# Optimization experiments

Hardware: AMD Instinct MI355X
Metric: run time of the kernel (lower is better)

The kernel has to match this reference:

```python
"""Hybrid streaming encoder trunk: one inference step for two request groups sharing weights.

Each of DEPTH layers:
  xn = RMSNorm(x)
  z  = xn @ W_in   (single combined projection; columns partitioned into
       [u_A | v_A | B | C | h | gate_A | gate_B])
  Mixer A (gMLP spatial gating, 128-position chunks, GMLP_GROUPS head groups):
       u, v = GELU(u_A), LayerNorm(GELU(v_A));  a = u * (tril(W_s[g]) v + b_s[g])
  Mixer B (short gated convolution): bconv = B * causal_depthwise_conv3(C * h)
  merge: m = sigmoid(gate_A) * (a @ W_pA) + sigmoid(gate_B) * (bconv @ W_pB)
  x = x + m @ W_o
  x = x + SwiGLU(RMSNorm(x))
Final RMSNorm.

Inputs:
  x_prompt   (BATCH, SEQ, D_MODEL)         first SEQ frames of new streams (positions 0..SEQ-1)
  x_sample   (DEC_BATCH, DEC_SEQ, D_MODEL) next frames of running streams (positions PAST_LEN..)
  state_conv (DEPTH, DEC_BATCH, CONV_WIDTH-1, WIDTH_B)  last 2 conv-input rows (C*h) per layer
  weights (see setup_inputs)
Outputs (tuple):
  y_prompt          (BATCH, SEQ, D_MODEL)
  y_sample          (DEC_BATCH, DEC_SEQ, D_MODEL)
  new_conv_prompt   (DEPTH, BATCH, CONV_WIDTH-1, WIDTH_B)       conv state left by the prompt group
  new_conv_sample   (DEPTH, DEC_BATCH, CONV_WIDTH-1, WIDTH_B)   updated conv state of the sample group
  new_gmlp_v_sample (DEPTH, DEC_BATCH, DEC_SEQ, WIDTH_A)        v rows of the new (partial) gMLP chunk
"""
import jax, jax.numpy as jnp
from jax import lax
import numpy as np

D_MODEL = 1024
BATCH = 32
SEQ = 2048
DEPTH = 4
DEC_BATCH = 32
DEC_SEQ = 32

GMLP_CHUNK = 128
GMLP_GROUPS = 8
WIDTH_A = D_MODEL
GMLP_HEAD = WIDTH_A // GMLP_GROUPS
WIDTH_B = D_MODEL
CONV_WIDTH = 3
D_FF = ((8 * D_MODEL // 3 + 255) // 256) * 256
EPS = 1e-6
SPLITS = (WIDTH_A, WIDTH_A, WIDTH_B, WIDTH_B, WIDTH_B, D_MODEL, D_MODEL)
IN_COLS = sum(SPLITS)
SPLIT_IDX = tuple(int(i) for i in np.cumsum(SPLITS)[:-1])


def rmsnorm(x, g):
    xf = x.astype(jnp.float32)
    r = lax.rsqrt(jnp.mean(xf * xf, axis=-1, keepdims=True) + EPS)
    return (xf * r).astype(x.dtype) * g


def layernorm(x, g, b):
    xf = x.astype(jnp.float32)
    mu = jnp.mean(xf, axis=-1, keepdims=True)
    var = jnp.mean(jnp.square(xf - mu), axis=-1, keepdims=True)
    return ((xf - mu) * lax.rsqrt(var + EPS)).astype(x.dtype) * g + b


def spatial_gate(v, w_s, b_s):
    """Causal per-group position mixing inside 128-position chunks.
    v: (B, L, WIDTH_A), chunks start at position 0 of v. w_s: (G, 128, 128), b_s: (G, 128)."""
    bsz, L, _ = v.shape
    n_chunks = -(-L // GMLP_CHUNK)
    pad = n_chunks * GMLP_CHUNK - L
    vp = jnp.pad(v, ((0, 0), (0, pad), (0, 0)))
    vr = vp.reshape(bsz, n_chunks, GMLP_CHUNK, GMLP_GROUPS, GMLP_HEAD)
    mask = jnp.tril(jnp.ones((GMLP_CHUNK, GMLP_CHUNK), dtype=bool))
    ws = jnp.where(mask[None], w_s, jnp.zeros_like(w_s))
    out = jnp.einsum('gij,bcjgd->bcigd', ws, vr) + b_s.T[None, None, :, :, None]
    return out.reshape(bsz, n_chunks * GMLP_CHUNK, WIDTH_A)[:, :L]


def mixer(xn, conv_prev, w_in, ln_g, ln_b, w_s, b_s, conv_w, w_pa, w_pb, w_o):
    """xn: (B, L, D); conv_prev: (B, 2, WIDTH_B). Returns (out, new conv rows, v rows)."""
    z = xn @ w_in
    u_a, v_a, bg, cg, hh, ga, gb = jnp.split(z, SPLIT_IDX, axis=-1)
    u = jax.nn.gelu(u_a, approximate=False)
    v = layernorm(jax.nn.gelu(v_a, approximate=False), ln_g, ln_b)
    a = u * spatial_gate(v, w_s, b_s)
    L = xn.shape[1]
    xc = jnp.concatenate([conv_prev, cg * hh], axis=1)
    conv = conv_w[0] * xc[:, :L] + conv_w[1] * xc[:, 1:L + 1] + conv_w[2] * xc[:, 2:]
    bconv = bg * conv
    m = jax.nn.sigmoid(ga) * (a @ w_pa) + jax.nn.sigmoid(gb) * (bconv @ w_pb)
    return m @ w_o, xc[:, -(CONV_WIDTH - 1):], v


def swiglu(x, w_gate, w_up, w_down):
    return (jax.nn.silu(x @ w_gate) * (x @ w_up)) @ w_down


def trunk(x, conv_states, norm_mix, w_in, ln_g, ln_b, w_s, b_s, conv_w,
          w_pa, w_pb, w_o, norm_ffn, w_gate, w_up, w_down, norm_final):
    new_conv, new_v = [], []
    for l in range(DEPTH):
        mo, c_new, v_rows = mixer(rmsnorm(x, norm_mix[l]), conv_states[l], w_in[l], ln_g[l], ln_b[l],
                                  w_s[l], b_s[l], conv_w[l], w_pa[l], w_pb[l], w_o[l])
        x = x + mo
        x = x + swiglu(rmsnorm(x, norm_ffn[l]), w_gate[l], w_up[l], w_down[l])
        new_conv.append(c_new)
        new_v.append(v_rows)
    return rmsnorm(x, norm_final), jnp.stack(new_conv), jnp.stack(new_v)


def setup_inputs(seed: int = 0) -> dict:
    key = jax.random.key(seed)
    ks = jax.random.split(key, 20)
    f32 = jnp.float32
    def nrm(k, shape, scale):
        return jax.random.normal(k, shape, f32) * scale
    return {
        "x_prompt": nrm(ks[0], (BATCH, SEQ, D_MODEL), 1.0),
        "x_sample": nrm(ks[1], (DEC_BATCH, DEC_SEQ, D_MODEL), 1.0),
        "state_conv": nrm(ks[2], (DEPTH, DEC_BATCH, CONV_WIDTH - 1, WIDTH_B), 1.0),
        "norm_mix": 1.0 + nrm(ks[3], (DEPTH, D_MODEL), 0.02),
        "w_in": nrm(ks[4], (DEPTH, D_MODEL, IN_COLS), D_MODEL ** -0.5),
        "gmlp_ln_g": 1.0 + nrm(ks[5], (DEPTH, WIDTH_A), 0.02),
        "gmlp_ln_b": nrm(ks[6], (DEPTH, WIDTH_A), 0.02),
        "w_s": nrm(ks[7], (DEPTH, GMLP_GROUPS, GMLP_CHUNK, GMLP_CHUNK), GMLP_CHUNK ** -0.5),
        "b_s": 1.0 + nrm(ks[8], (DEPTH, GMLP_GROUPS, GMLP_CHUNK), 0.02),
        "conv_w": nrm(ks[9], (DEPTH, CONV_WIDTH, WIDTH_B), CONV_WIDTH ** -0.5),
        "w_pa": nrm(ks[10], (DEPTH, WIDTH_A, D_MODEL), WIDTH_A ** -0.5),
        "w_pb": nrm(ks[11], (DEPTH, WIDTH_B, D_MODEL), WIDTH_B ** -0.5),
        "w_o": nrm(ks[12], (DEPTH, D_MODEL, D_MODEL), 0.5 * D_MODEL ** -0.5),
        "norm_ffn": 1.0 + nrm(ks[13], (DEPTH, D_MODEL), 0.02),
        "w_gate": nrm(ks[14], (DEPTH, D_MODEL, D_FF), D_MODEL ** -0.5),
        "w_up": nrm(ks[15], (DEPTH, D_MODEL, D_FF), D_MODEL ** -0.5),
        "w_down": nrm(ks[16], (DEPTH, D_FF, D_MODEL), 0.5 * D_FF ** -0.5),
        "norm_final": 1.0 + nrm(ks[17], (D_MODEL,), 0.02),
    }


def reference(x_prompt, x_sample, state_conv, norm_mix, w_in, gmlp_ln_g, gmlp_ln_b, w_s, b_s,
              conv_w, w_pa, w_pb, w_o, norm_ffn, w_gate, w_up, w_down, norm_final):
    params = (norm_mix, w_in, gmlp_ln_g, gmlp_ln_b, w_s, b_s, conv_w,
              w_pa, w_pb, w_o, norm_ffn, w_gate, w_up, w_down, norm_final)
    zero_conv = jnp.zeros((DEPTH, x_prompt.shape[0], CONV_WIDTH - 1, WIDTH_B), dtype=x_prompt.dtype)
    y_prompt, new_conv_prompt, _ = trunk(x_prompt, zero_conv, *params)
    y_sample, new_conv_sample, new_gmlp_v_sample = trunk(x_sample, state_conv, *params)
    return (y_prompt, y_sample, new_conv_prompt, new_conv_sample, new_gmlp_v_sample)
```

## Files before the change

### kernel.hip

```cpp
#include <hip/hip_runtime.h>
#include <hip/hip_cooperative_groups.h>
#include <cstdio>
#include <cstdint>
namespace cg = cooperative_groups;

#ifndef PHASE_MASK
#define PHASE_MASK 511
#endif
#ifndef PROBE_DUP
#define PROBE_DUP 0
#endif
#ifndef MK_MULTI
#define MK_MULTI 0
#endif

constexpr int MP = 65536, MS = 1024, MT = MP + MS, DM = 1024, NL = 4, DFF = 2816, NIN = 7168;
constexpr float EPS = 1e-6f;
constexpr size_t OUT_YS = (size_t)MP * DM, OUT_NCP = OUT_YS + (size_t)MS * DM, OUT_NCS = OUT_NCP + (size_t)NL * 32 * 2 * DM, OUT_V = OUT_NCS + (size_t)NL * 32 * 2 * DM;
constexpr size_t OUT_TOTAL = OUT_V + (size_t)NL * 32 * 32 * DM;

constexpr size_t MiB = (size_t)1 << 20;
constexpr size_t WS_SSQM = 0, WS_SSQF = 5 * MiB, WS_LNS = 10 * MiB;
constexpr size_t WS_CTL = 20 * MiB, CTL_BYTES = 16384;
constexpr size_t WS_W = 24 * MiB;
// ... 7 lines not shown
static_assert(WS_W + NL * LW_BYTES <= WS_XB, "weights overflow");

namespace pg8 {
#define PG8_LAS __attribute__((address_space(3)))
typedef unsigned short bf16_t;
typedef short bf16x8 __attribute__((ext_vector_type(8)));
typedef float f32x4 __attribute__((ext_vector_type(4)));
typedef float f32x2 __attribute__((ext_vector_type(2)));
typedef unsigned u32x4 __attribute__((ext_vector_type(4)));
typedef unsigned u32x2 __attribute__((ext_vector_type(2)));
constexpr int BM = 256, BK = 64, HALF = 128, HTB = HALF * BK * 2, STAGE_BYTES = 8 * HTB, NXCD = 8, WGM = 8;

__host__ __device__ __forceinline__ int lds_byte(int r, int c) { const int st = (r >> 4) * 2 + (c >> 5), rr = r & 15, cc = c & 31, ob = rr * 64 + cc * 2; return st * 1024 + (ob ^ (((ob >> 9) & 1) << 5)); }
__host__ __device__ __forceinline__ void stage_rc(int b, int& R, int& C) { const int st = b / 1024, sb = b % 1024, swz = sb ^ (((sb >> 9) & 1) << 5); R = (st >> 1) * 16 + swz / 64; C = (st & 1) * 32 + (swz % 64) / 2; }
__host__ __device__ __forceinline__ int perm32(int rho) { const int n = rho >> 4, i = rho & 15; return 8 * (i >> 2) + 4 * n + (i & 3); }

struct Unit { int pm, pn; };
struct Gemm { const bf16_t* A; const bf16_t* Bt; int M, N, K, lda, asplit_pn, asplit_off; };

struct StaticOrder {
    int nM, nN, nwg, G, c;
    __host__ __device__ void init(int M, int N, int G_, int c_) { nM = M / BM; nN = N / BM; nwg = nM * nN; G = G_; c = c_; }
    __host__ __device__ bool next(int i, Unit& u) const {
        const long L = (long)i * G + c; if (L >= nwg) return false;
        int wgid = (int)L; { const int q = nwg / NXCD, r = nwg % NXCD, xcd = wgid % NXCD, off = wgid / NXCD; wgid = (xcd < r ? xcd * (q + 1) : r * (q + 1) + (xcd - r) * q) + off; }
        const int nig = WGM * nN, gid = wgid / nig, fm = gid * WGM, gsz = (nM - fm) < WGM ? (nM - fm) : WGM;
        u.pm = fm + ((wgid % nig) % gsz); u.pn = (wgid % nig) / gsz; return true;
    }
    __device__ __forceinline__ void a_ready(const Unit&) const {}
    __device__ __forceinline__ void done(const Unit&) const {}
};

__device__ __forceinline__ unsigned cvt_pk_bf16(float lo, float hi) { unsigned r; asm volatile("v_cvt_pk_bf16_f32 %0, %1, %2" : "=v"(r) : "v"(lo), "v"(hi)); return r; }
__device__ __forceinline__ float bf_lo(unsigned w) { return __uint_as_float(w << 16); }
__device__ __forceinline__ float bf_hi(unsigned w) { return __uint_as_float(w & 0xffff0000u); }
__device__ __forceinline__ f32x2 gelu_pk(f32x2 v) {
    const f32x2 av = __builtin_elementwise_abs(v), d = av * 0.2316418882f + 1.0f;
    f32x2 t; t.x = __builtin_amdgcn_rcpf(d.x); t.y = __builtin_amdgcn_rcpf(d.y);
    f32x2 q = t * 0.5307027145f + (-0.7265760135f); q = q * t + 0.7107068705f; q = q * t + (-0.142248368f); q = q * t + 0.127414796f; q = q * t;
    const f32x2 s = (v * v) * (-0.72134752044f);
    f32x2 e; e.x = __builtin_amdgcn_exp2f(s.x); e.y = __builtin_amdgcn_exp2f(s.y);
    const f32x2 m = v * (q * e), r = v - m;
    f32x2 o; o.x = v.x < 0.f ? m.x : r.x; o.y = v.y < 0.f ? m.y : r.y; return o;
}
__device__ __forceinline__ f32x4 gelu4(f32x4 v) { const f32x2 a = gelu_pk((f32x2){v[0], v[1]}), b = gelu_pk((f32x2){v[2], v[3]}); return (f32x4){a.x, a.y, b.x, b.y}; }
__device__ __forceinline__ float sigmoidf_(float x) { return __builtin_amdgcn_rcpf(1.0f + __builtin_amdgcn_exp2f(x * -1.44269504f)); }
__device__ __forceinline__ f32x4 sigmoid4(f32x4 v) { return (f32x4){sigmoidf_(v[0]), sigmoidf_(v[1]), sigmoidf_(v[2]), sigmoidf_(v[3])}; }
__device__ __forceinline__ u32x4 pack8(f32x4 v0, f32x4 v1) { u32x4 w; w.x = cvt_pk_bf16(v0[0], v0[1]); w.y = cvt_pk_bf16(v0[2], v0[3]); w.z = cvt_pk_bf16(v1[0], v1[1]); w.w = cvt_pk_bf16(v1[2], v1[3]); return w; }
__device__ __forceinline__ float rstd_of(const float* slots, int row) { const f32x4* s = (const f32x4*)(slots + (size_t)row * 16); const f32x4 t = (s[0] + s[1]) + (s[2] + s[3]);
    return __builtin_amdgcn_rsqf(((t[0] + t[1]) + (t[2] + t[3])) * (1.0f / 1024.0f) + EPS); }

__device__ __forceinline__ void wave_rstd(const float* slots, int rowbase, int lane, int fr, float (&rs)[2][4]) {
    float val[2];
#pragma unroll
    for (int ai = 0; ai < 2; ++ai) { const f32x4* s = (const f32x4*)(slots + (size_t)(rowbase + ai * HALF + lane) * 16); const f32x4 t = (s[0] + s[1]) + (s[2] + s[3]);
        val[ai] = __builtin_amdgcn_rsqf(((t[0] + t[1]) + (t[2] + t[3])) * (1.0f / 1024.0f) + EPS); }
#pragma unroll
    for (int ai = 0; ai < 2; ++ai)
#pragma unroll
        for (int m = 0; m < 4; ++m) rs[ai][m] = __shfl(val[ai], m * 16 + fr);
}
__device__ __forceinline__ f32x4 unpk_lo(u32x4 w) { return (f32x4){bf_lo(w[0]), bf_hi(w[0]), bf_lo(w[1]), bf_hi(w[1])}; }
__device__ __forceinline__ f32x4 unpk_hi(u32x4 w) { return (f32x4){bf_lo(w[2]), bf_hi(w[2]), bf_lo(w[3]), bf_hi(w[3])}; }

struct EpiA {
    static constexpr bool PERM = true, AFTER_DRAIN = false;
    bf16_t* AB; bf16_t* GV; bf16_t* CH; const float* ssq; float* lns;
    __device__ __forceinline__ void operator()(const f32x4 (&acc)[2][2][4][2], const Unit& u, int wr, int wc, int fr, int fq) const {
        const int row0 = u.pm * BM + wr * 64 + fr, cw = wc * 32 + 8 * fq, pn = u.pn;
        float rsv[2][4]; wave_rstd(ssq, u.pm * BM + wr * 64, fr + 16 * fq, fr, rsv);
        if (pn < 4) {
#pragma unroll
            for (int ai = 0; ai < 2; ++ai)
#pragma unroll
                for (int m = 0; m < 4; ++m) { const int row = row0 + ai * HALF + m * 16; const float rs = rsv[ai][m]; bf16_t* rowp = AB + (size_t)row * 2048 + pn * 256 + cw;
#pragma unroll
                    for (int bj = 0; bj < 2; ++bj) *(u32x4*)(rowp + bj * HALF) = pack8(gelu4(acc[ai][bj][m][0] * rs), gelu4(acc[ai][bj][m][1] * rs)); }
        } else if (pn < 8) {
#pragma unroll
            for (int ai = 0; ai < 2; ++ai)
#pragma unroll
                for (int m = 0; m < 4; ++m) { const int row = row0 + ai * HALF + m * 16; const float rs = rsv[ai][m]; bf16_t* rowp = GV + (size_t)row * 1024 + (pn - 4) * 256 + cw;
                    float s = 0.f, q = 0.f;
#pragma unroll
                    for (int bj = 0; bj < 2; ++bj) { const u32x4 w = pack8(gelu4(acc[ai][bj][m][0] * rs), gelu4(acc[ai][bj][m][1] * rs)); *(u32x4*)(rowp + bj * HALF) = w;
#pragma unroll
                        for (int e = 0; e < 4; ++e) { const float a = bf_lo(w[e]), b = bf_hi(w[e]); s += a + b; q += a * a + b * b; } }
                    s += __shfl_xor(s, 16); s += __shfl_xor(s, 32); q += __shfl_xor(q, 16); q += __shfl_xor(q, 32);
                    if (fq == 0) *(f32x2*)(lns + ((size_t)row * 16 + (pn - 4) * 4 + wc) * 2) = (f32x2){s, q}; }
        } else if (pn < 12) {
#pragma unroll
            for (int ai = 0; ai < 2; ++ai)
#pragma unroll
                for (int m = 0; m < 4; ++m) { const int row = row0 + ai * HALF + m * 16; const float rs = rsv[ai][m]; bf16_t* rowp = AB + (size_t)row * 2048 + 1024 + (pn - 8) * 256 + cw;
#pragma unroll
                    for (int bj = 0; bj < 2; ++bj) *(u32x4*)(rowp + bj * HALF) = pack8(acc[ai][bj][m][0] * rs, acc[ai][bj][m][1] * rs); }
        } else {
#pragma unroll
            for (int ai = 0; ai < 2; ++ai)
#pragma unroll
                for (int m = 0; m < 4; ++m) { const int row = row0 + ai * HALF + m * 16; const float rs = rsv[ai][m]; const float rs2 = rs * rs;
                    *(u32x4*)(CH + (size_t)row * 1024 + (pn - 12) * 128 + cw) = pack8(acc[ai][0][m][0] * acc[ai][1][m][0] * rs2, acc[ai][0][m][1] * acc[ai][1][m][1] * rs2); }
        }
    }
};
struct EpiC {
    static constexpr bool PERM = true, AFTER_DRAIN = false;
    bf16_t* T;
    __device__ __forceinline__ void operator()(const f32x4 (&acc)[2][2][4][2], const Unit& u, int wr, int wc, int fr, int fq) const {
        const int row0 = u.pm * BM + wr * 64 + fr, cw = u.pn * 256 + wc * 32 + 8 * fq;
#pragma unroll
        for (int ai = 0; ai < 2; ++ai)
#pragma unroll
            for (int m = 0; m < 4; ++m) { bf16_t* rowp = T + (size_t)(row0 + ai * HALF + m * 16) * 2048 + cw;
#pragma unroll
                for (int bj = 0; bj < 2; ++bj) *(u32x4*)(rowp + bj * HALF) = pack8(acc[ai][bj][m][0], acc[ai][bj][m][1]); }
    }
};
struct EpiD {
    static constexpr bool PERM = true, AFTER_DRAIN = false;
    const bf16_t* T; bf16_t* MM; const float* ssq;
    __device__ __forceinline__ void operator()(const f32x4 (&acc)[2][2][4][2], const Unit& u, int wr, int wc, int fr, int fq) const {
        const int row0 = u.pm * BM + wr * 64 + fr, cw = u.pn * 128 + wc * 32 + 8 * fq;
        float rsv[2][4]; wave_rstd(ssq, u.pm * BM + wr * 64, fr + 16 * fq, fr, rsv);
#pragma unroll
        for (int ai = 0; ai < 2; ++ai) {
            u32x4 tt[4][2];
#pragma unroll
            for (int m = 0; m < 4; ++m) { const bf16_t* tp = T + (size_t)(row0 + ai * HALF + m * 16) * 2048 + cw; tt[m][0] = *(const u32x4*)tp; tt[m][1] = *(const u32x4*)(tp + 1024); }
#pragma unroll
            for (int m = 0; m < 4; ++m) { const int row = row0 + ai * HALF + m * 16; const float rs = rsv[ai][m];
                const u32x4 t1 = tt[m][0], t2 = tt[m][1];
                const f32x4 a0 = sigmoid4(acc[ai][0][m][0] * rs), a1 = sigmoid4(acc[ai][0][m][1] * rs), b0 = sigmoid4(acc[ai][1][m][0] * rs), b1 = sigmoid4(acc[ai][1][m][1] * rs);
                const f32x4 p0 = {bf_lo(t1[0]), bf_hi(t1[0]), bf_lo(t1[1]), bf_hi(t1[1])}, p1 = {bf_lo(t1[2]), bf_hi(t1[2]), bf_lo(t1[3]), bf_hi(t1[3])};
                const f32x4 q0 = {bf_lo(t2[0]), bf_hi(t2[0]), bf_lo(t2[1]), bf_hi(t2[1])}, q1 = {bf_lo(t2[2]), bf_hi(t2[2]), bf_lo(t2[3]), bf_hi(t2[3])};
                *(u32x4*)(MM + (size_t)row * 1024 + cw) = pack8(a0 * p0 + b0 * q0, a1 * p1 + b1 * q1); }
            asm volatile("" ::: "memory");
        }
    }
};
struct EpiRes {
    static constexpr bool PERM = true, AFTER_DRAIN = false;
    bf16_t* xb; float* ssq;
    __device__ __forceinline__ void operator()(const f32x4 (&acc)[2][2][4][2], const Unit& u, int wr, int wc, int fr, int fq) const {
        const int row0 = u.pm * BM + wr * 64 + fr, cw = u.pn * BM + wc * 32 + 8 * fq;
#pragma unroll
        for (int ai = 0; ai < 2; ++ai) {
            u32x4 xo[4][2];
#pragma unroll
            for (int m = 0; m < 4; ++m)
#pragma unroll
                for (int bj = 0; bj < 2; ++bj) xo[m][bj] = *(const u32x4*)(xb + (size_t)(row0 + ai * HALF + m * 16) * DM + cw + bj * HALF);
#pragma unroll
            for (int m = 0; m < 4; ++m) { const int row = row0 + ai * HALF + m * 16; float q = 0.f;
#pragma unroll
                for (int bj = 0; bj < 2; ++bj) { const u32x4 w = pack8(acc[ai][bj][m][0] + unpk_lo(xo[m][bj]), acc[ai][bj][m][1] + unpk_hi(xo[m][bj]));
                    *(u32x4*)(xb + (size_t)row * DM + cw + bj * HALF) = w;
#pragma unroll
                    for (int e = 0; e < 4; ++e) { const float a = bf_lo(w[e]), b = bf_hi(w[e]); q += a * a + b * b; } }
                q += __shfl_xor(q, 16); q += __shfl_xor(q, 32);
                if (fq == 0) ssq[(size_t)row * 16 + u.pn * 4 + wc] = q; }
            asm volatile("" ::: "memory");
        }
    }
};
struct EpiF {
    static constexpr bool PERM = true, AFTER_DRAIN = false;
    bf16_t* H; const float* ssq;
    __device__ __forceinline__ void operator()(const f32x4 (&acc)[2][2][4][2], const Unit& u, int wr, int wc, int fr, int fq) const {
        const int row0 = u.pm * BM + wr * 64 + fr, cw = u.pn * 128 + wc * 32 + 8 * fq;
        float rsv[2][4]; wave_rstd(ssq, u.pm * BM + wr * 64, fr + 16 * fq, fr, rsv);
#pragma unroll
        for (int ai = 0; ai < 2; ++ai)
#pragma unroll
            for (int m = 0; m < 4; ++m) { const int row = row0 + ai * HALF + m * 16; const float rs = rsv[ai][m];
                const f32x4 g0 = acc[ai][0][m][0] * rs, g1 = acc[ai][0][m][1] * rs, u0 = acc[ai][1][m][0] * rs, u1 = acc[ai][1][m][1] * rs;
                *(u32x4*)(H + (size_t)row * DFF + cw) = pack8(g0 * sigmoid4(g0) * u0, g1 * sigmoid4(g1) * u1); }
    }
};

template <class Epi, class Sched>
__device__ __forceinline__ void gemm_phase(PG8_LAS unsigned char* lds, const Gemm g, const Sched& S, const Epi& E) {
    int tid = threadIdx.x; asm volatile("" : "+v"(tid));
    const int wid = __builtin_amdgcn_readfirstlane(tid >> 6), lane = tid & 63, wr = wid >> 2, wc = wid & 3, fr = lane & 15, fq = lane >> 4;
    const int K = g.K, nt = K / BK, lda = g.lda;
    unsigned voffA[2], voffB[2];
#pragma unroll
    for (int i = 0; i < 2; ++i) { int R, C; stage_rc(tid * 16 + i * 8192, R, C); const int Rb = Epi::PERM ? ((R & ~31) + perm32(R & 31)) : R;
        voffA[i] = (unsigned)(R * lda + C) * 2u; voffB[i] = (unsigned)(Rb * K + C) * 2u; }
    const size_t kstep = (size_t)(BK * 2);
    const size_t hstepA = (size_t)HALF * lda * 2, hstepB = (size_t)HALF * K * 2;
    const size_t tstepA = 2 * hstepA, tstepB = 2 * hstepB;
    const unsigned ldsw = (unsigned)wid * 1024u;
    const int aoff = lds_byte(wr * 64 + fr, fq * 8), boff = lds_byte(wc * 32 + fr, fq * 8);
#define PG8_SA(b, h) (((b) * 2 + (h)) * HTB)
#define PG8_SB(b, h) ((4 + (b) * 2 + (h)) * HTB)
#define PG8_STAGE(bufoff, gbase, voff) do { _Pragma("unroll") for (int _i = 0; _i < 2; ++_i) \
        __builtin_amdgcn_global_load_lds((const unsigned*)((const char*)(gbase) + (voff)[_i]), (PG8_LAS unsigned*)(lds + (bufoff) + ldsw + _i * 8192), 16, 0, 0); } while (0)
#define PG8_LDA(dst, b, h) do { _Pragma("unroll") for (int m = 0; m < 4; ++m) _Pragma("unroll") for (int k = 0; k < 2; ++k) dst[m][k] = *(const PG8_LAS bf16x8*)(lds + PG8_SA(b, h) + aoff + m * 2048 + k * 1024); } while (0)
#define PG8_LDB(dst, b, h) do { _Pragma("unroll") for (int n = 0; n < 2; ++n) _Pragma("unroll") for (int k = 0; k < 2; ++k) dst[n][k] = *(const PG8_LAS bf16x8*)(lds + PG8_SB(b, h) + boff + n * 2048 + k * 1024); } while (0)
#define PG8_MMA(ai, bj, At, Bt) do { __builtin_amdgcn_s_setprio(1); _Pragma("unroll") for (int m = 0; m < 4; ++m) _Pragma("unroll") for (int n = 0; n < 2; ++n) _Pragma("unroll") for (int k = 0; k < 2; ++k) \
        acc[ai][bj][m][n] = __builtin_amdgcn_mfma_f32_16x16x32_bf16(Bt[n][k], At[m][k], acc[ai][bj][m][n], 0, 0, 0); __builtin_amdgcn_s_setprio(0); } while (0)
#define PG8_WAIT_V(n) asm volatile("s_waitcnt vmcnt(" #n ")" ::: "memory")
#define PG8_WAIT_L(n) asm volatile("s_waitcnt lgkmcnt(" #n ")" ::: "memory")
#define PG8_BAR __builtin_amdgcn_s_barrier()
#define PG8_SCHED __builtin_amdgcn_sched_barrier(0)
#define PG8_APTR(u) ((const char*)g.A + (size_t)(u).pm * tstepA + (((u).pn >= g.asplit_pn) ? (size_t)g.asplit_off * 2 : (size_t)0))
    Unit cur, nxt; int ui = 0;
    if (!S.next(0, cur)) return;
    f32x4 acc[2][2][4][2];
#pragma unroll
    for (int a = 0; a < 2; ++a)
#pragma unroll
        for (int b = 0; b < 2; ++b)
#pragma unroll
            for (int m = 0; m < 4; ++m)
#pragma unroll
                for (int n = 0; n < 2; ++n) acc[a][b][m][n] = (f32x4){0.f, 0.f, 0.f, 0.f};
    bf16x8 At[4][2], B0[2][2], B1[2][2];
    const char* cA = PG8_APTR(cur); const char* cB = (const char*)g.Bt + (size_t)cur.pn * tstepB;
    S.a_ready(cur);
    PG8_STAGE(PG8_SB(0, 0), cB, voffB); PG8_STAGE(PG8_SA(0, 0), cA, voffA); PG8_STAGE(PG8_SB(0, 1), cB + hstepB, voffB); PG8_STAGE(PG8_SA(0, 1), cA + hstepA, voffA);
    if (wr == 1) PG8_BAR;
    PG8_WAIT_V(4); PG8_BAR;
    PG8_STAGE(PG8_SB(1, 0), cB + kstep, voffB); PG8_STAGE(PG8_SA(1, 0), cA + kstep, voffA); PG8_STAGE(PG8_SB(1, 1), cB + hstepB + kstep, voffB);
    PG8_WAIT_V(6); PG8_BAR;
    for (;;) {
        const bool has_next = S.next(ui + 1, nxt);
        const char* nA = has_next ? PG8_APTR(nxt) : cA; const char* nB = has_next ? (const char*)g.Bt + (size_t)nxt.pn * tstepB : cB;
        for (int t = 0; t < nt; t += 2) {
            const bool last = (t == nt - 2);
            const char* a1 = cA + (size_t)(t + 1) * kstep;
            const char* a2 = last ? nA : cA + (size_t)(t + 2) * kstep; const char* b2 = last ? nB : cB + (size_t)(t + 2) * kstep;
            const char* a3 = a2 + kstep; const char* b3 = b2 + kstep;
            if (last && has_next) S.a_ready(nxt);
            PG8_LDB(B0, 0, 0); PG8_SCHED; PG8_LDA(At, 0, 0); PG8_STAGE(PG8_SA(1, 1), a1 + hstepA, voffA);
            PG8_WAIT_L(8); PG8_BAR; PG8_WAIT_L(0); PG8_MMA(0, 0, At, B0); PG8_BAR; PG8_SCHED;
            PG8_LDB(B1, 0, 1); PG8_STAGE(PG8_SB(0, 0), b2, voffB);
            PG8_BAR; PG8_WAIT_L(0); PG8_MMA(0, 1, At, B1); PG8_BAR;
            PG8_LDA(At, 0, 1); PG8_STAGE(PG8_SA(0, 0), a2, voffA);
            PG8_BAR; PG8_WAIT_L(0); PG8_MMA(1, 0, At, B0); PG8_BAR; PG8_SCHED;
            PG8_STAGE(PG8_SB(0, 1), b2 + hstepB, voffB);
            PG8_WAIT_V(6); PG8_BAR; PG8_MMA(1, 1, At, B1); PG8_BAR;
            PG8_LDB(B0, 1, 0); PG8_SCHED; PG8_LDA(At, 1, 0); PG8_STAGE(PG8_SA(0, 1), a2 + hstepA, voffA);
            PG8_WAIT_L(8); PG8_BAR; PG8_WAIT_L(0); PG8_MMA(0, 0, At, B0); PG8_BAR; PG8_SCHED;
            PG8_LDB(B1, 1, 1); PG8_STAGE(PG8_SB(1, 0), b3, voffB);
            PG8_BAR; PG8_WAIT_L(0); PG8_MMA(0, 1, At, B1); PG8_BAR;
            PG8_LDA(At, 1, 1); PG8_STAGE(PG8_SA(1, 0), a3, voffA);
            PG8_BAR; PG8_WAIT_L(0); PG8_MMA(1, 0, At, B0); PG8_BAR; PG8_SCHED;
            PG8_STAGE(PG8_SB(1, 1), b3 + hstepB, voffB);
            PG8_WAIT_V(6); PG8_BAR; PG8_MMA(1, 1, At, B1); PG8_BAR;
        }
        E(acc, cur, wr, wc, fr, fq); S.done(cur);
        if (!has_next) break;
#pragma unroll
        for (int a = 0; a < 2; ++a)
#pragma unroll
            for (int b = 0; b < 2; ++b)
#pragma unroll
                for (int m = 0; m < 4; ++m)
#pragma unroll
                    for (int n = 0; n < 2; ++n) acc[a][b][m][n] = (f32x4){0.f, 0.f, 0.f, 0.f};
        cur = nxt; cA = nA; cB = nB; ++ui;
    }
    PG8_WAIT_V(0);
    if (wr == 0) PG8_BAR;
    PG8_BAR;
#undef PG8_APTR
#undef PG8_SA
#undef PG8_SB
#undef PG8_STAGE
#undef PG8_LDA
#undef PG8_LDB
#undef PG8_MMA
#undef PG8_WAIT_V
#undef PG8_WAIT_L
#undef PG8_BAR
#undef PG8_SCHED
}
}

using pg8::bf16_t; using pg8::f32x4; using pg8::u32x4; using pg8::u32x2; using pg8::bf16x8;
using pg8::cvt_pk_bf16; using pg8::bf_lo; using pg8::bf_hi;

struct Params {
    const float* x_prompt; const float* x_sample; const float* state_conv; const float* norm_mix; const float* w_in; const float* ln_g; const float* ln_b;
    const float* w_s; const float* b_s; const float* conv_w; const float* w_pa; const float* w_pb; const float* w_o; const float* norm_ffn;
    const float* w_gate; const float* w_up; const float* w_down; const float* norm_final;
    float* out; unsigned char* ws; int ph_lo, ph_hi;
};
constexpr int LDS_BYTES = pg8::STAGE_BYTES + 256;
constexpr int NPHASE = 2 + 7 * NL;

__device__ __forceinline__ void transpose_tile(const float* __restrict__ src, int ld, int k0, int col0, const float* __restrict__ scale, bf16_t* __restrict__ dst, int K, float* t, int tid) {
    const int r = tid >> 4, c4 = tid & 15;
#pragma unroll
    for (int pass = 0; pass < 2; ++pass) { const int k = r + 32 * pass; const f32x4 v = *(const f32x4*)(src + (size_t)(k0 + k) * ld + col0 + 4 * c4); const float s = scale ? scale[k0 + k] : 1.0f;
        t[k * 65 + 4 * c4 + 0] = v[0] * s; t[k * 65 + 4 * c4 + 1] = v[1] * s; t[k * 65 + 4 * c4 + 2] = v[2] * s; t[k * 65 + 4 * c4 + 3] = v[3] * s; }
    __syncthreads();
    const int n = tid >> 3, kc = tid & 7; u32x4 w;
    w.x = cvt_pk_bf16(t[(8 * kc + 0) * 65 + n], t[(8 * kc + 1) * 65 + n]); w.y = cvt_pk_bf16(t[(8 * kc + 2) * 65 + n], t[(8 * kc + 3) * 65 + n]);
    w.z = cvt_pk_bf16(t[(8 * kc + 4) * 65 + n], t[(8 * kc + 5) * 65 + n]); w.w = cvt_pk_bf16(t[(8 * kc + 6) * 65 + n], t[(8 * kc + 7) * 65 + n]);
    *(u32x4*)(dst + (size_t)n * K + k0 + 8 * kc) = w;
    __syncthreads();
// ... 10 lines not shown
        if (r < IT_WIN) { const int ntile = r >> 4, kt = r & 15, n0 = ntile * 64; int col;
            if (n0 < 3072) col = n0; else if (n0 < 5120) { const int t = n0 - 3072; col = ((t & 128) ? 4096 : 3072) + (t >> 8) * 128 + (t & 127); } else { const int t = n0 - 5120; col = ((t & 128) ? 6144 : 5120) + (t >> 8) * 128 + (t & 127); }
            transpose_tile(p.w_in + (size_t)l * DM * NIN, NIN, kt * 64, col, p.norm_mix + l * DM, (bf16_t*)(lw + LW_WIN) + (size_t)n0 * DM, DM, ldsf, tid); continue; }
        r -= IT_WIN;
        if (r < IT_WPAB) { const int ntile = r >> 4, kt = r & 15, n0 = ntile * 64;
            const float* src = (n0 < 1024) ? p.w_pa + (size_t)l * DM * DM : p.w_pb + (size_t)l * DM * DM;
            transpose_tile(src, DM, kt * 64, n0 & 1023, nullptr, (bf16_t*)(lw + LW_WPAB) + (size_t)n0 * DM, DM, ldsf, tid); continue; }
        r -= IT_WPAB;
        if (r < IT_WO) { const int ntile = r >> 4, kt = r & 15, n0 = ntile * 64;
            transpose_tile(p.w_o + (size_t)l * DM * DM, DM, kt * 64, n0, nullptr, (bf16_t*)(lw + LW_WO) + (size_t)n0 * DM, DM, ldsf, tid); continue; }
        r -= IT_WO;
        if (r < IT_WGU) { const int ntile = r >> 4, kt = r & 15, n0 = ntile * 64;
            const float* src = ((n0 & 128) ? p.w_up : p.w_gate) + (size_t)l * DM * DFF; const int col = (n0 >> 8) * 128 + (n0 & 127);
            transpose_tile(src, DFF, kt * 64, col, p.norm_ffn + l * DM, (bf16_t*)(lw + LW_WGU) + (size_t)n0 * DM, DM, ldsf, tid); continue; }
        r -= IT_WGU;
        { const int ntile = r / (DFF / 64), kt = r % (DFF / 64), n0 = ntile * 64;
            transpose_tile(p.w_down + (size_t)l * DFF * DM, DM, kt * 64, n0, nullptr, (bf16_t*)(lw + LW_WD) + (size_t)n0 * DFF, DFF, ldsf, tid); }
    }
    for (int i = b * 512 + tid; i < NL * 8 * 128 * 128; i += G * 512) {
        const int l = i >> 17, rem = i & 131071, ii = (rem >> 7) & 127, jj = rem & 127;
        const float* wsrc = p.w_s + (size_t)(i - rem);
        const int grp = rem >> 14;
        unsigned char* lw = ws + WS_W + (size_t)l * LW_BYTES;
        const float vp = (jj <= ii) ? p.w_s[i] : 0.f;
        const float vs = ((ii >> 5) == (jj >> 5) && (jj & 31) <= (ii & 31)) ? wsrc[grp * 16384 + (ii & 31) * 128 + (jj & 31)] : 0.f;
        ((bf16_t*)(lw + LW_WSP))[rem] = (bf16_t)(cvt_pk_bf16(vp, 0.f) & 0xffffu);
        ((bf16_t*)(lw + LW_WSS))[rem] = (bf16_t)(cvt_pk_bf16(vs, 0.f) & 0xffffu);
    }
    { const int wave = tid >> 6, lane = tid & 63; bf16_t* xb = (bf16_t*)(ws + WS_XB);
      for (int row = b * 8 + wave; row < MT; row += G * 8) {
          const float* xr = (row < MP) ? p.x_prompt + (size_t)row * DM : p.x_sample + (size_t)(row - MP) * DM; float q = 0.f;
#pragma unroll
          for (int j = 0; j < 4; ++j) { const f32x4 v = *(const f32x4*)(xr + 4 * (lane + 64 * j)); q += (v[0] * v[0] + v[1] * v[1]) + (v[2] * v[2] + v[3] * v[3]);
              u32x2 w; w.x = cvt_pk_bf16(v[0], v[1]); w.y = cvt_pk_bf16(v[2], v[3]); *(u32x2*)(xb + (size_t)row * DM + 4 * (lane + 64 * j)) = w; }
#pragma unroll
          for (int o = 32; o >= 1; o >>= 1) q += __shfl_xor(q, o);
          if (lane < 4) ((f32x4*)(ssqm + (size_t)row * 16))[lane] = (f32x4){lane == 0 ? q : 0.f, 0.f, 0.f, 0.f};
      } }
}

constexpr int VT_PITCH = 136;
__device__ __forceinline__ void gate_conv_phase(const Params& p, int l, unsigned char* lds) {
    unsigned char* ws = p.ws;
    const float* lns = (const float*)(ws + WS_LNS);
    bf16_t* AB = (bf16_t*)(ws + WS_AB); const bf16_t* GV = (const bf16_t*)(ws + WS_GV); const bf16_t* CH = (const bf16_t*)(ws + WS_CH);
    const unsigned char* lw = ws + WS_W + (size_t)l * LW_BYTES;
    bf16_t* vT = (bf16_t*)lds;
    float* mr = (float*)(lds + 128 * VT_PITCH * 2);
    int tid = threadIdx.x; asm volatile("" : "+v"(tid));
    const int lane = tid & 63, w = tid >> 6, fr = lane & 15, fq = lane >> 4;
    const int jg = tid >> 5, cq = tid & 31;
    const int ci = tid & 15;
    const int nks = (w >> 1) + 1;
    for (int item = blockIdx.x; item < (MT / 128) * 8; item += gridDim.x) {
        const int ct = item >> 3, g = item & 7, row0 = ct * 128, c0 = g * 128; const bool smp = ct >= MP / 128;
        const f32x4 lg = *(const f32x4*)(p.ln_g + l * DM + c0 + 4 * cq), lb = *(const f32x4*)(p.ln_b + l * DM + c0 + 4 * cq);
        const bf16_t* Wsrc = (const bf16_t*)(lw + (smp ? LW_WSS : LW_WSP)) + g * 16384 + (16 * w + fr) * 128 + 8 * fq;
        bf16x8 wf[4];
#pragma unroll
        for (int ks = 0; ks < 4; ++ks) wf[ks] = *(const bf16x8*)(Wsrc + 32 * ks);
        const int irow = 16 * w + fr; const float bs = p.b_s[(l * 8 + g) * 128 + (smp ? (irow & 31) : irow)];
        const float* cwp = p.conv_w + (size_t)l * 3 * DM + c0 + 8 * ci;
        const f32x4 w0a = *(const f32x4*)(cwp), w0b = *(const f32x4*)(cwp + 4), w1a = *(const f32x4*)(cwp + DM), w1b = *(const f32x4*)(cwp + DM + 4), w2a = *(const f32x4*)(cwp + 2 * DM), w2b = *(const f32x4*)(cwp + 2 * DM + 4);
        const f32x4* sl = (const f32x4*)(lns + (size_t)(row0 + (tid >> 2)) * 32 + (tid & 3) * 8);
        const f32x4 sl0 = sl[0], sl1 = sl[1];
        u32x2 gv[8];
#pragma unroll
        for (int jj = 0; jj < 8; ++jj) gv[jj] = *(const u32x2*)(GV + (size_t)(row0 + 8 * jg + jj) * DM + c0 + 4 * cq);
        bf16_t* rowp = AB + (size_t)(row0 + irow) * 2048 + c0 + 8 * fq;
        u32x4 uu[4];
#pragma unroll
        for (int pp = 0; pp < 4; ++pp) uu[pp] = *(const u32x4*)(rowp + 32 * pp);
        { float sm = (sl0[0] + sl0[2]) + (sl1[0] + sl1[2]), sq = (sl0[1] + sl0[3]) + (sl1[1] + sl1[3]);
          sm += __shfl_xor(sm, 1); sq += __shfl_xor(sq, 1); sm += __shfl_xor(sm, 2); sq += __shfl_xor(sq, 2);
          if ((tid & 3) == 0) { const float mean = sm * (1.0f / 1024.0f), var = sq * (1.0f / 1024.0f) - mean * mean; mr[2 * (tid >> 2)] = mean; mr[2 * (tid >> 2) + 1] = __builtin_amdgcn_rsqf(fmaxf(var, 0.f) + EPS); } }
        __syncthreads();
        { float v[8][4];
#pragma unroll
          for (int jj = 0; jj < 8; ++jj) { const float mean = mr[2 * (8 * jg + jj)], rstd = mr[2 * (8 * jg + jj) + 1];
              v[jj][0] = (bf_lo(gv[jj].x) - mean) * rstd * lg[0] + lb[0]; v[jj][1] = (bf_hi(gv[jj].x) - mean) * rstd * lg[1] + lb[1];
              v[jj][2] = (bf_lo(gv[jj].y) - mean) * rstd * lg[2] + lb[2]; v[jj][3] = (bf_hi(gv[jj].y) - mean) * rstd * lg[3] + lb[3];
              if (smp) *(f32x4*)(p.out + OUT_V + ((size_t)l * MS + (row0 + 8 * jg + jj - MP)) * DM + c0 + 4 * cq) = (f32x4){v[jj][0], v[jj][1], v[jj][2], v[jj][3]}; }
#pragma unroll
          for (int e = 0; e < 4; ++e) { u32x4 wv; wv.x = cvt_pk_bf16(v[0][e], v[1][e]); wv.y = cvt_pk_bf16(v[2][e], v[3][e]); wv.z = cvt_pk_bf16(v[4][e], v[5][e]); wv.w = cvt_pk_bf16(v[6][e], v[7][e]);
              *(u32x4*)(vT + (4 * cq + e) * VT_PITCH + 8 * jg) = wv; } }
        u32x4 ch0[4], ch1[4], ch2[4], bg[4];
#pragma unroll
        for (int vv = 0; vv < 4; ++vv) { const int i = (tid >> 4) + 32 * vv, row = row0 + i, c = c0 + 8 * ci; const int pos = smp ? ((row - MP) & 31) : (row & 2047);
            const u32x4 z4 = {0u, 0u, 0u, 0u};
            ch0[vv] = *(const u32x4*)(CH + (size_t)row * DM + c);
            ch1[vv] = (pos >= 1) ? *(const u32x4*)(CH + (size_t)(row - 1) * DM + c) : z4;
            ch2[vv] = (pos >= 2) ? *(const u32x4*)(CH + (size_t)(row - 2) * DM + c) : z4;
            bg[vv] = *(const u32x4*)(AB + (size_t)row * 2048 + 1024 + c); }
        __syncthreads();
        { f32x4 acc[8];
#pragma unroll
          for (int dt = 0; dt < 8; ++dt) acc[dt] = (f32x4){0.f, 0.f, 0.f, 0.f};
#pragma unroll
          for (int ks = 0; ks < 4; ++ks) if (ks < nks) {
#pragma unroll
              for (int dt = 0; dt < 8; ++dt) { const int d = 32 * (dt >> 1) + 8 * (fr >> 2) + 4 * (dt & 1) + (fr & 3);
                  const bf16x8 vf = *(const bf16x8*)(vT + d * VT_PITCH + 32 * ks + 8 * fq);
                  acc[dt] = __builtin_amdgcn_mfma_f32_16x16x32_bf16(vf, wf[ks], acc[dt], 0, 0, 0); } }
#pragma unroll
          for (int pp = 0; pp < 4; ++pp) { const f32x4 s0 = acc[2 * pp] + bs, s1 = acc[2 * pp + 1] + bs;
              const f32x4 u0 = {bf_lo(uu[pp][0]), bf_hi(uu[pp][0]), bf_lo(uu[pp][1]), bf_hi(uu[pp][1])}, u1 = {bf_lo(uu[pp][2]), bf_hi(uu[pp][2]), bf_lo(uu[pp][3]), bf_hi(uu[pp][3])};
              *(u32x4*)(rowp + 32 * pp) = pg8::pack8(u0 * s0, u1 * s1); } }
#pragma unroll
        for (int vv = 0; vv < 4; ++vv) { const int i = (tid >> 4) + 32 * vv, row = row0 + i, c = c0 + 8 * ci; const int pos = smp ? ((row - MP) & 31) : (row & 2047);
            float f0[8], f1[8], f2[8], o[8];
#pragma unroll
            for (int e = 0; e < 4; ++e) { f0[2 * e] = bf_lo(ch0[vv][e]); f0[2 * e + 1] = bf_hi(ch0[vv][e]); f1[2 * e] = bf_lo(ch1[vv][e]); f1[2 * e + 1] = bf_hi(ch1[vv][e]); f2[2 * e] = bf_lo(ch2[vv][e]); f2[2 * e + 1] = bf_hi(ch2[vv][e]); }
            if (smp && pos < 2) { const int sq = (row - MP) >> 5; const float* stp = p.state_conv + ((size_t)(l * 32 + sq) * 2) * DM + c;
                if (pos == 0) { const f32x4 a = *(const f32x4*)(stp + DM), bq = *(const f32x4*)(stp + DM + 4); f1[0] = a[0]; f1[1] = a[1]; f1[2] = a[2]; f1[3] = a[3]; f1[4] = bq[0]; f1[5] = bq[1]; f1[6] = bq[2]; f1[7] = bq[3]; }
                { const float* s2 = stp + (pos == 0 ? 0 : DM); const f32x4 a = *(const f32x4*)(s2), bq = *(const f32x4*)(s2 + 4); f2[0] = a[0]; f2[1] = a[1]; f2[2] = a[2]; f2[3] = a[3]; f2[4] = bq[0]; f2[5] = bq[1]; f2[6] = bq[2]; f2[7] = bq[3]; } }
#pragma unroll
            for (int e = 0; e < 4; ++e) { o[e] = w0a[e] * f2[e] + w1a[e] * f1[e] + w2a[e] * f0[e]; o[4 + e] = w0b[e] * f2[4 + e] + w1b[e] * f1[4 + e] + w2b[e] * f0[4 + e]; }
            u32x4 ov;
#pragma unroll
            for (int e = 0; e < 4; ++e) ov[e] = cvt_pk_bf16(o[2 * e] * bf_lo(bg[vv][e]), o[2 * e + 1] * bf_hi(bg[vv][e]));
            *(u32x4*)(AB + (size_t)row * 2048 + 1024 + c) = ov;
            const int lastpos = smp ? 31 : 2047;
            if (pos >= lastpos - 1) { float* op = smp ? p.out + OUT_NCS + (((size_t)l * 32 + ((row - MP) >> 5)) * 2 + (pos - (lastpos - 1))) * DM + c
                                                      : p.out + OUT_NCP + (((size_t)l * 32 + (row >> 11)) * 2 + (pos - (lastpos - 1))) * DM + c;
                *(f32x4*)op = (f32x4){f0[0], f0[1], f0[2], f0[3]}; *(f32x4*)(op + 4) = (f32x4){f0[4], f0[5], f0[6], f0[7]}; } }
        __syncthreads();
    }
}

__device__ __forceinline__ void final_norm_phase(const Params& p) {
    const float* ssq = (const float*)(p.ws + WS_SSQM); const bf16_t* xb = (const bf16_t*)(p.ws + WS_XB);
    const size_t n8 = (size_t)MT * DM / 8;
    for (size_t i = (size_t)blockIdx.x * 512 + threadIdx.x; i < n8; i += (size_t)gridDim.x * 512) {
        const int row = (int)(i >> 7), c = (int)(i & 127) * 8; const float rs = pg8::rstd_of(ssq, row);
        const u32x4 w = *(const u32x4*)(xb + i * 8); const f32x4 g0 = *(const f32x4*)(p.norm_final + c), g1 = *(const f32x4*)(p.norm_final + c + 4);
        ((f32x4*)p.out)[2 * i] = pg8::unpk_lo(w) * rs * g0; ((f32x4*)p.out)[2 * i + 1] = pg8::unpk_hi(w) * rs * g1; }
}

#define LAS __attribute__((address_space(3)))
#define XB_TMO      128
#define XB_XCNT(j)  (256  + 64 * (j))
#define XB_XSUB(j)  (1280 + 64 * (j))
#define XB_XGEN(j)  (2304 + 64 * (j))
#define XB_TOP      3328
#define XB_TOPGEN   3392
#define XCD_BAR_WORDS 3456
#define XB_SPIN_CAP (1u << 18)

__device__ __forceinline__ unsigned xb_ld(unsigned* p)              { return __hip_atomic_load(p, __ATOMIC_RELAXED, __HIP_MEMORY_SCOPE_AGENT); }
__device__ __forceinline__ unsigned xb_add(unsigned* p, unsigned v) { return __hip_atomic_fetch_add(p, v, __ATOMIC_RELAXED, __HIP_MEMORY_SCOPE_AGENT); }
__device__ __forceinline__ unsigned xb_xcc_id() { return (unsigned)__builtin_amdgcn_s_getreg((3 << 11) | 20) & 0xFu; }
#define XB_SPIN(cond, bar) do { unsigned _sp = 0; while (cond) { __builtin_amdgcn_s_sleep(1); \
    if ((++_sp & 255u) == 0u) { if (xb_ld(&(bar)[XB_TMO])) break; if (_sp > XB_SPIN_CAP) { atomicAdd(&(bar)[XB_TMO], 1u); break; } } } } while (0)

struct XcdBarrier {
    unsigned* bar; unsigned x;
    volatile LAS unsigned* st;
};

__device__ __forceinline__ XcdBarrier xcd_barrier_post(unsigned* bar, volatile LAS unsigned* st) {
    XcdBarrier b; b.bar = bar; b.x = xb_xcc_id(); b.st = st;
    if (threadIdx.x == 0) (void)xb_add(&bar[XB_XCNT(b.x)], 1u);
    return b;
}
__device__ __forceinline__ void xcd_barrier_complete(unsigned* bar, unsigned x, unsigned& nloc, unsigned& nx) {
    const unsigned G = gridDim.x * gridDim.y * gridDim.z;
    unsigned sum, cnt, mine, sp = 0u;
    for (;;) {
        sum = 0u; cnt = 0u; mine = 0u;
#pragma unroll
        for (unsigned j = 0; j < 16; ++j) { const unsigned c = xb_ld(&bar[XB_XCNT(j)]); sum += c; cnt += (c > 0u) ? 1u : 0u; mine = (j == x) ? c : mine; }
        if (sum == G) break;
        __builtin_amdgcn_s_sleep(1);
        if ((++sp & 255u) == 0u) { if (xb_ld(&bar[XB_TMO])) break; if (sp > XB_SPIN_CAP) { atomicAdd(&bar[XB_TMO], 1u); break; } }
    }
    nloc = mine > 0u ? mine : 1u; nx = cnt > 0u ? cnt : 1u;
}

__device__ __forceinline__ void xcd_barrier(const XcdBarrier& b) {
    asm volatile("s_waitcnt vmcnt(0)" ::: "memory");
    __syncthreads();
    if (threadIdx.x == 0) {
        unsigned* bar = b.bar;
        __builtin_amdgcn_s_waitcnt(0);
        unsigned nloc = b.st[0], nx = b.st[1];
        if (nloc == 0u) { xcd_barrier_complete(bar, b.x, nloc, nx); b.st[0] = nloc; b.st[1] = nx; }
// ... 108 lines not shown
```

Measured before the change: 11.76 ms.

## Restructure GEMM LDS schedule and prefetch loads across gate/conv phase items

Several latency-hiding changes land together. The GEMM main loop gets a new default schedule that loads both B fragments before the A fragment and issues paired MMAs per barrier, with the prologue staging reordered to match. The spatial-gate/conv phase now loads the next item's LayerNorm stats, v and u rows before the current item's sync, and keeps the spatial weight fragments in registers across items. The rstd and EpiD epilogues also hoist their global loads earlier, which raises register pressure and could cut occupancy or cause spills.

Measured after the change: 11.52 ms. 2.0% less time.

```diff
diff --git a/kernel.hip b/kernel.hip
--- a/kernel.hip
+++ b/kernel.hip
@@ -83,9 +83,11 @@
 
 __device__ __forceinline__ void wave_rstd(const float* slots, int rowbase, int lane, int fr, float (&rs)[2][4]) {
     float val[2];
-#pragma unroll
-    for (int ai = 0; ai < 2; ++ai) { const f32x4* s = (const f32x4*)(slots + (size_t)(rowbase + ai * HALF + lane) * 16); const f32x4 t = (s[0] + s[1]) + (s[2] + s[3]);
-        val[ai] = __builtin_amdgcn_rsqf(((t[0] + t[1]) + (t[2] + t[3])) * (1.0f / 1024.0f) + EPS); }
+    const f32x4* sa = (const f32x4*)(slots + (size_t)(rowbase + lane) * 16); const f32x4* sb = (const f32x4*)(slots + (size_t)(rowbase + HALF + lane) * 16);
+    const f32x4 a0 = sa[0], a1 = sa[1], a2 = sa[2], a3 = sa[3], b0 = sb[0], b1 = sb[1], b2 = sb[2], b3 = sb[3];
+    __builtin_amdgcn_sched_barrier(0);
+    { const f32x4 t = (a0 + a1) + (a2 + a3); val[0] = __builtin_amdgcn_rsqf(((t[0] + t[1]) + (t[2] + t[3])) * (1.0f / 1024.0f) + EPS); }
+    { const f32x4 t = (b0 + b1) + (b2 + b3); val[1] = __builtin_amdgcn_rsqf(((t[0] + t[1]) + (t[2] + t[3])) * (1.0f / 1024.0f) + EPS); }
 #pragma unroll
     for (int ai = 0; ai < 2; ++ai)
 #pragma unroll
@@ -153,12 +155,15 @@
     const bf16_t* T; bf16_t* MM; const float* ssq;
     __device__ __forceinline__ void operator()(const f32x4 (&acc)[2][2][4][2], const Unit& u, int wr, int wc, int fr, int fq) const {
         const int row0 = u.pm * BM + wr * 64 + fr, cw = u.pn * 128 + wc * 32 + 8 * fq;
+        u32x4 tt[4][2];
+#pragma unroll
+        for (int m = 0; m < 4; ++m) { const bf16_t* tp = T + (size_t)(row0 + m * 16) * 2048 + cw; tt[m][0] = *(const u32x4*)tp; tt[m][1] = *(const u32x4*)(tp + 1024); }
         float rsv[2][4]; wave_rstd(ssq, u.pm * BM + wr * 64, fr + 16 * fq, fr, rsv);
 #pragma unroll
         for (int ai = 0; ai < 2; ++ai) {
-            u32x4 tt[4][2];
-#pragma unroll
-            for (int m = 0; m < 4; ++m) { const bf16_t* tp = T + (size_t)(row0 + ai * HALF + m * 16) * 2048 + cw; tt[m][0] = *(const u32x4*)tp; tt[m][1] = *(const u32x4*)(tp + 1024); }
+            if (ai == 1) {
+#pragma unroll
+                for (int m = 0; m < 4; ++m) { const bf16_t* tp = T + (size_t)(row0 + HALF + m * 16) * 2048 + cw; tt[m][0] = *(const u32x4*)tp; tt[m][1] = *(const u32x4*)(tp + 1024); } }
 #pragma unroll
             for (int m = 0; m < 4; ++m) { const int row = row0 + ai * HALF + m * 16; const float rs = rsv[ai][m];
                 const u32x4 t1 = tt[m][0], t2 = tt[m][1];
@@ -210,7 +215,10 @@
     }
 };
 
-template <class Epi, class Sched>
+#ifndef PG8_SP2
+#define PG8_SP2 true
+#endif
+template <class Epi, class Sched, bool SP2 = PG8_SP2>
 __device__ __forceinline__ void gemm_phase(PG8_LAS unsigned char* lds, const Gemm g, const Sched& S, const Epi& E) {
     int tid = threadIdx.x; asm volatile("" : "+v"(tid));
     const int wid = __builtin_amdgcn_readfirstlane(tid >> 6), lane = tid & 63, wr = wid >> 2, wc = wid & 3, fr = lane & 15, fq = lane >> 4;
@@ -251,11 +259,19 @@
     bf16x8 At[4][2], B0[2][2], B1[2][2];
     const char* cA = PG8_APTR(cur); const char* cB = (const char*)g.Bt + (size_t)cur.pn * tstepB;
     S.a_ready(cur);
+    if constexpr (SP2) {
+        PG8_STAGE(PG8_SB(0, 0), cB, voffB); PG8_STAGE(PG8_SB(0, 1), cB + hstepB, voffB); PG8_STAGE(PG8_SA(0, 0), cA, voffA); PG8_STAGE(PG8_SA(0, 1), cA + hstepA, voffA);
+        if (wr == 1) PG8_BAR;
+        PG8_WAIT_V(2); PG8_BAR;
+        PG8_STAGE(PG8_SB(1, 0), cB + kstep, voffB); PG8_STAGE(PG8_SA(1, 0), cA + kstep, voffA); PG8_STAGE(PG8_SB(1, 1), cB + hstepB + kstep, voffB);
+        PG8_WAIT_V(6); PG8_BAR;
+    } else {
     PG8_STAGE(PG8_SB(0, 0), cB, voffB); PG8_STAGE(PG8_SA(0, 0), cA, voffA); PG8_STAGE(PG8_SB(0, 1), cB + hstepB, voffB); PG8_STAGE(PG8_SA(0, 1), cA + hstepA, voffA);
     if (wr == 1) PG8_BAR;
     PG8_WAIT_V(4); PG8_BAR;
     PG8_STAGE(PG8_SB(1, 0), cB + kstep, voffB); PG8_STAGE(PG8_SA(1, 0), cA + kstep, voffA); PG8_STAGE(PG8_SB(1, 1), cB + hstepB + kstep, voffB);
     PG8_WAIT_V(6); PG8_BAR;
+    }
     for (;;) {
         const bool has_next = S.next(ui + 1, nxt);
         const char* nA = has_next ? PG8_APTR(nxt) : cA; const char* nB = has_next ? (const char*)g.Bt + (size_t)nxt.pn * tstepB : cB;
@@ -265,6 +281,16 @@
             const char* a2 = last ? nA : cA + (size_t)(t + 2) * kstep; const char* b2 = last ? nB : cB + (size_t)(t + 2) * kstep;
             const char* a3 = a2 + kstep; const char* b3 = b2 + kstep;
             if (last && has_next) S.a_ready(nxt);
+            if constexpr (SP2) {
+            PG8_LDB(B0, 0, 0); PG8_LDB(B1, 0, 1); PG8_SCHED; PG8_LDA(At, 0, 0); PG8_STAGE(PG8_SA(1, 1), a1 + hstepA, voffA);
+            PG8_WAIT_V(8); PG8_WAIT_L(0); PG8_BAR; PG8_MMA(0, 0, At, B0); PG8_MMA(0, 1, At, B1); PG8_BAR; PG8_SCHED;
+            PG8_LDA(At, 0, 1); PG8_STAGE(PG8_SB(0, 0), b2, voffB); PG8_STAGE(PG8_SB(0, 1), b2 + hstepB, voffB); PG8_STAGE(PG8_SA(0, 0), a2, voffA);
+            PG8_WAIT_V(8); PG8_WAIT_L(0); PG8_BAR; PG8_MMA(1, 0, At, B0); PG8_MMA(1, 1, At, B1); PG8_BAR; PG8_SCHED;
+            PG8_LDB(B0, 1, 0); PG8_LDB(B1, 1, 1); PG8_SCHED; PG8_LDA(At, 1, 0); PG8_STAGE(PG8_SA(0, 1), a2 + hstepA, voffA);
+            PG8_WAIT_V(8); PG8_WAIT_L(0); PG8_BAR; PG8_MMA(0, 0, At, B0); PG8_MMA(0, 1, At, B1); PG8_BAR; PG8_SCHED;
+            PG8_LDA(At, 1, 1); PG8_STAGE(PG8_SB(1, 0), b3, voffB); PG8_STAGE(PG8_SB(1, 1), b3 + hstepB, voffB); PG8_STAGE(PG8_SA(1, 0), a3, voffA);
+            PG8_WAIT_V(8); PG8_WAIT_L(0); PG8_BAR; PG8_MMA(1, 0, At, B0); PG8_MMA(1, 1, At, B1); PG8_BAR; PG8_SCHED;
+            } else {
             PG8_LDB(B0, 0, 0); PG8_SCHED; PG8_LDA(At, 0, 0); PG8_STAGE(PG8_SA(1, 1), a1 + hstepA, voffA);
             PG8_WAIT_L(8); PG8_BAR; PG8_WAIT_L(0); PG8_MMA(0, 0, At, B0); PG8_BAR; PG8_SCHED;
             PG8_LDB(B1, 0, 1); PG8_STAGE(PG8_SB(0, 0), b2, voffB);
@@ -281,6 +307,7 @@
             PG8_BAR; PG8_WAIT_L(0); PG8_MMA(1, 0, At, B0); PG8_BAR; PG8_SCHED;
             PG8_STAGE(PG8_SB(1, 1), b3 + hstepB, voffB);
             PG8_WAIT_V(6); PG8_BAR; PG8_MMA(1, 1, At, B1); PG8_BAR;
+            }
         }
         E(acc, cur, wr, wc, fr, fq); S.done(cur);
         if (!has_next) break;
@@ -397,25 +424,32 @@
     const int jg = tid >> 5, cq = tid & 31;
     const int ci = tid & 15;
     const int nks = (w >> 1) + 1;
-    for (int item = blockIdx.x; item < (MT / 128) * 8; item += gridDim.x) {
-        const int ct = item >> 3, g = item & 7, row0 = ct * 128, c0 = g * 128; const bool smp = ct >= MP / 128;
+    const int total = (MT / 128) * 8;
+    int item = blockIdx.x; if (item >= total) return;
+    const int g = item & 7, c0 = g * 128, irow = 16 * w + fr;
+    const bf16_t* WsP = (const bf16_t*)(lw + LW_WSP) + g * 16384 + irow * 128 + 8 * fq;
+    bf16x8 wf[4];
+#pragma unroll
+    for (int ks = 0; ks < 4; ++ks) wf[ks] = *(const bf16x8*)(WsP + 32 * ks);
+    float bs = p.b_s[(l * 8 + g) * 128 + irow];
+    const float* cwp = p.conv_w + (size_t)l * 3 * DM + c0 + 8 * ci;
+    bool was_smp = false;
+    f32x4 sl0, sl1; u32x2 gv[8]; u32x4 uu[4];
+#define GC_LOAD(it) do { const int r0_ = ((it) >> 3) * 128; \
+        const f32x4* sl_ = (const f32x4*)(lns + (size_t)(r0_ + (tid >> 2)) * 32 + (tid & 3) * 8); sl0 = sl_[0]; sl1 = sl_[1]; \
+        _Pragma("unroll") for (int jj = 0; jj < 8; ++jj) gv[jj] = *(const u32x2*)(GV + (size_t)(r0_ + 8 * jg + jj) * DM + c0 + 4 * cq); } while (0)
+#define GC_LOADU(it) do { const int r0_ = ((it) >> 3) * 128; \
+        _Pragma("unroll") for (int pp = 0; pp < 4; ++pp) uu[pp] = *(const u32x4*)(AB + (size_t)(r0_ + irow) * 2048 + c0 + 8 * fq + 32 * pp); } while (0)
+    GC_LOAD(item); GC_LOADU(item);
+    for (;;) {
+        const int ct = item >> 3, row0 = ct * 128; const bool smp = ct >= MP / 128;
+        if (smp && !was_smp) {
+            const bf16_t* WsS = (const bf16_t*)(lw + LW_WSS) + g * 16384 + irow * 128 + 8 * fq;
+#pragma unroll
+            for (int ks = 0; ks < 4; ++ks) wf[ks] = *(const bf16x8*)(WsS + 32 * ks);
+            bs = p.b_s[(l * 8 + g) * 128 + (irow & 31)]; was_smp = true; }
+        bf16_t* rowp = AB + (size_t)(row0 + irow) * 2048 + c0 + 8 * fq;
         const f32x4 lg = *(const f32x4*)(p.ln_g + l * DM + c0 + 4 * cq), lb = *(const f32x4*)(p.ln_b + l * DM + c0 + 4 * cq);
-        const bf16_t* Wsrc = (const bf16_t*)(lw + (smp ? LW_WSS : LW_WSP)) + g * 16384 + (16 * w + fr) * 128 + 8 * fq;
-        bf16x8 wf[4];
-#pragma unroll
-        for (int ks = 0; ks < 4; ++ks) wf[ks] = *(const bf16x8*)(Wsrc + 32 * ks);
-        const int irow = 16 * w + fr; const float bs = p.b_s[(l * 8 + g) * 128 + (smp ? (irow & 31) : irow)];
-        const float* cwp = p.conv_w + (size_t)l * 3 * DM + c0 + 8 * ci;
-        const f32x4 w0a = *(const f32x4*)(cwp), w0b = *(const f32x4*)(cwp + 4), w1a = *(const f32x4*)(cwp + DM), w1b = *(const f32x4*)(cwp + DM + 4), w2a = *(const f32x4*)(cwp + 2 * DM), w2b = *(const f32x4*)(cwp + 2 * DM + 4);
-        const f32x4* sl = (const f32x4*)(lns + (size_t)(row0 + (tid >> 2)) * 32 + (tid & 3) * 8);
-        const f32x4 sl0 = sl[0], sl1 = sl[1];
-        u32x2 gv[8];
-#pragma unroll
-        for (int jj = 0; jj < 8; ++jj) gv[jj] = *(const u32x2*)(GV + (size_t)(row0 + 8 * jg + jj) * DM + c0 + 4 * cq);
-        bf16_t* rowp = AB + (size_t)(row0 + irow) * 2048 + c0 + 8 * fq;
-        u32x4 uu[4];
-#pragma unroll
-        for (int pp = 0; pp < 4; ++pp) uu[pp] = *(const u32x4*)(rowp + 32 * pp);
         { float sm = (sl0[0] + sl0[2]) + (sl1[0] + sl1[2]), sq = (sl0[1] + sl0[3]) + (sl1[1] + sl1[3]);
           sm += __shfl_xor(sm, 1); sq += __shfl_xor(sq, 1); sm += __shfl_xor(sm, 2); sq += __shfl_xor(sq, 2);
           if ((tid & 3) == 0) { const float mean = sm * (1.0f / 1024.0f), var = sq * (1.0f / 1024.0f) - mean * mean; mr[2 * (tid >> 2)] = mean; mr[2 * (tid >> 2) + 1] = __builtin_amdgcn_rsqf(fmaxf(var, 0.f) + EPS); } }
@@ -437,6 +471,8 @@
             ch1[vv] = (pos >= 1) ? *(const u32x4*)(CH + (size_t)(row - 1) * DM + c) : z4;
             ch2[vv] = (pos >= 2) ? *(const u32x4*)(CH + (size_t)(row - 2) * DM + c) : z4;
             bg[vv] = *(const u32x4*)(AB + (size_t)row * 2048 + 1024 + c); }
+        const int nitem = item + (int)gridDim.x; const bool has_next = nitem < total;
+        if (has_next) GC_LOAD(nitem);
         __syncthreads();
         { f32x4 acc[8];
 #pragma unroll
@@ -451,6 +487,8 @@
           for (int pp = 0; pp < 4; ++pp) { const f32x4 s0 = acc[2 * pp] + bs, s1 = acc[2 * pp + 1] + bs;
               const f32x4 u0 = {bf_lo(uu[pp][0]), bf_hi(uu[pp][0]), bf_lo(uu[pp][1]), bf_hi(uu[pp][1])}, u1 = {bf_lo(uu[pp][2]), bf_hi(uu[pp][2]), bf_lo(uu[pp][3]), bf_hi(uu[pp][3])};
               *(u32x4*)(rowp + 32 * pp) = pg8::pack8(u0 * s0, u1 * s1); } }
+        if (has_next) GC_LOADU(nitem);
+        const f32x4 w0a = *(const f32x4*)(cwp), w0b = *(const f32x4*)(cwp + 4), w1a = *(const f32x4*)(cwp + DM), w1b = *(const f32x4*)(cwp + DM + 4), w2a = *(const f32x4*)(cwp + 2 * DM), w2b = *(const f32x4*)(cwp + 2 * DM + 4);
 #pragma unroll
         for (int vv = 0; vv < 4; ++vv) { const int i = (tid >> 4) + 32 * vv, row = row0 + i, c = c0 + 8 * ci; const int pos = smp ? ((row - MP) & 31) : (row & 2047);
             float f0[8], f1[8], f2[8], o[8];
@@ -470,13 +508,18 @@
                                                       : p.out + OUT_NCP + (((size_t)l * 32 + (row >> 11)) * 2 + (pos - (lastpos - 1))) * DM + c;
                 *(f32x4*)op = (f32x4){f0[0], f0[1], f0[2], f0[3]}; *(f32x4*)(op + 4) = (f32x4){f0[4], f0[5], f0[6], f0[7]}; } }
         __syncthreads();
-    }
+        if (!has_next) break;
+        item = nitem;
+    }
+#undef GC_LOAD
+#undef GC_LOADU
 }
 
 __device__ __forceinline__ void final_norm_phase(const Params& p) {
     const float* ssq = (const float*)(p.ws + WS_SSQM); const bf16_t* xb = (const bf16_t*)(p.ws + WS_XB);
     const size_t n8 = (size_t)MT * DM / 8;
-    for (size_t i = (size_t)blockIdx.x * 512 + threadIdx.x; i < n8; i += (size_t)gridDim.x * 512) {
+    int tid = threadIdx.x; asm volatile("" : "+v"(tid));
+    for (size_t i = (size_t)blockIdx.x * 512 + tid; i < n8; i += (size_t)gridDim.x * 512) {
         const int row = (int)(i >> 7), c = (int)(i & 127) * 8; const float rs = pg8::rstd_of(ssq, row);
         const u32x4 w = *(const u32x4*)(xb + i * 8); const f32x4 g0 = *(const f32x4*)(p.norm_final + c), g1 = *(const f32x4*)(p.norm_final + c + 4);
         ((f32x4*)p.out)[2 * i] = pg8::unpk_lo(w) * rs * g0; ((f32x4*)p.out)[2 * i + 1] = pg8::unpk_hi(w) * rs * g1; }
```
